# Kernel tuning notes

Measured on AMD Instinct MI355X. Metric: run time of the kernel, lower is better.

## Reference

```python
"""Interleaved hybrid decoder trunk: 4 pre-norm residual layers.

Layer i uses token mixer (i mod 3): 0 = dilated sliding-window attention (LongNet-style
mixture of dilations, T5 relative bias), 1 = multi-scale causal pooling mixer (PoolFormer
style), 2 = chunked causal spatial-gating MLP (gMLP style). Each mixer is followed by a
SwiGLU FFN and a gated per-layer input embedding (Gemma-3n style). Final RMSNorm.

Inputs:  x (BATCH, SEQ, D_MODEL), p (DEPTH, BATCH, SEQ, 256), plus parameters.
Output:  (BATCH, SEQ, D_MODEL).
"""
import jax, jax.numpy as jnp
from jax import lax
import numpy as np

D_MODEL = 1024
BATCH = 4
SEQ = 8192
DEPTH = 4

N_MIXERS = 3
A_DILATIONS = (1, 4, 16)
A_GROUPS = 3
A_HEADS_PER_GROUP = 8
A_HEAD_DIM = 64
A_GROUP_WIDTH = A_HEADS_PER_GROUP * A_HEAD_DIM
A_STEPS = 128
A_BLOCK = 128
A_HEADS_TOTAL = A_GROUPS * A_HEADS_PER_GROUP
REL_BUCKETS = 32
REL_MAX_EXACT = REL_BUCKETS // 2
REL_MAX_DIST = 2048
B_WINDOWS = (2, 4, 8, 16)
B_GROUPS = 4
B_GROUP_WIDTH = D_MODEL // B_GROUPS
C_CHUNK = 128
C_GROUPS = 4
C_GROUP_WIDTH = D_MODEL // C_GROUPS
FFN_HIDDEN = -(-8 * D_MODEL // (3 * 256)) * 256
PLE_DIM = 256
N_A = (DEPTH + 2) // 3
N_B = (DEPTH + 1) // 3
N_C = DEPTH // 3
EPS = 1e-6
NEG = -1e30


def rmsnorm(x, g):
    xf = x.astype(jnp.float32)
    y = xf * lax.rsqrt(jnp.mean(xf * xf, axis=-1, keepdims=True) + EPS)
    return (y * g.astype(jnp.float32)).astype(x.dtype)


def t5_bucket(n):
    nf = np.maximum(n, 1).astype(np.float32)
    large = REL_MAX_EXACT + (np.log(nf / REL_MAX_EXACT) / np.log(REL_MAX_DIST / REL_MAX_EXACT)
                             * (REL_BUCKETS - REL_MAX_EXACT)).astype(np.int32)
    large = np.minimum(large, REL_BUCKETS - 1)
    return np.where(n < REL_MAX_EXACT, n, large).astype(np.int32)


def rel_bias_block(table_g, d):
    i = np.arange(A_BLOCK)[:, None]
    j = np.arange(2 * A_BLOCK)[None, :]
    rel = A_BLOCK + i - j
    valid = (rel >= 0) & (rel <= A_STEPS)
    bucket = t5_bucket(np.where(valid, rel, 0) * d)
    bias = jnp.transpose(table_g[bucket], (2, 0, 1))
    return bias, valid


def banded_branch(q, k, v, bias, valid):
    N, L, H, Dh = q.shape
    nb = -(-L // A_BLOCK)
    Lp = nb * A_BLOCK
    pad = ((0, 0), (0, Lp - L), (0, 0), (0, 0))
    qb, kb, vb = [jnp.pad(t, pad).reshape(N, nb, A_BLOCK, H, Dh) for t in (q, k, v)]

    def with_prev(t):
        prev = jnp.pad(t, ((0, 0), (1, 0), (0, 0), (0, 0), (0, 0)))[:, :-1]
        return jnp.concatenate([prev, t], axis=2)

    kk, vv = with_prev(kb), with_prev(vb)
    s = jnp.einsum('nbqhd,nbkhd->nhbqk', qb, kk).astype(jnp.float32) * (Dh ** -0.5)
    s = s + bias[:, None].astype(jnp.float32)
    key_pos = (np.arange(nb)[:, None, None] * A_BLOCK + np.arange(2 * A_BLOCK)[None, None, :] - A_BLOCK)
    mask = valid[None] & (key_pos >= 0)
    s = jnp.where(mask, s, NEG)
    m = jnp.max(s, axis=-1, keepdims=True)
    e = jnp.exp(s - m)
    den = jnp.sum(e, axis=-1, keepdims=True)
    o = jnp.einsum('nhbqk,nbkhd->nbqhd', (e / den).astype(v.dtype), vv)
    lse = (m + jnp.log(den))[..., 0]
    o = o.reshape(N, Lp, H, Dh)[:, :L]
    lse = jnp.transpose(lse, (0, 2, 3, 1)).reshape(N, Lp, H)[:, :L]
    return o, lse


def mixer_dilated(h, w_qkv, w_o, rel_table):
    B, S, _ = h.shape
    H, Dh = A_HEADS_PER_GROUP, A_HEAD_DIM
    qkv = (h @ w_qkv).reshape(B, S, 3, A_GROUPS, H, Dh)
    outs, lses = [], []
    for g, d in enumerate(A_DILATIONS):
        L = S // d

        def to_phase(t):
            return t.reshape(B, L, d, H, Dh).transpose(0, 2, 1, 3, 4).reshape(B * d, L, H, Dh)

        q, k, v = (to_phase(qkv[:, :, c, g]) for c in range(3))
        bias, valid = rel_bias_block(rel_table[:, g * H:(g + 1) * H], d)
        o, lse = banded_branch(q, k, v, bias, valid)
        outs.append(o.reshape(B, d, L, H, Dh).transpose(0, 2, 1, 3, 4).reshape(B, S, H, Dh))
        lses.append(lse.reshape(B, d, L, H).transpose(0, 2, 1, 3).reshape(B, S, H))
    w = jax.nn.softmax(jnp.stack(lses), axis=0)
    o = jnp.einsum('gbsh,gbshd->bshd', w, jnp.stack(outs).astype(jnp.float32))
    return o.reshape(B, S, A_GROUP_WIDTH).astype(h.dtype) @ w_o


def mixer_pool(h, w_in, w_grp, scale, w_out):
    B, S, _ = h.shape
    y = (h @ w_in).reshape(B, S, B_GROUPS, B_GROUP_WIDTH)
    pos = jnp.arange(1, S + 1, dtype=jnp.float32)[:, None]
    pooled = []
    for g, win in enumerate(B_WINDOWS):
        yg = y[:, :, g].astype(jnp.float32)
        c = jnp.cumsum(yg, axis=1)
        c_prev = jnp.pad(c, ((0, 0), (win, 0), (0, 0)))[:, :S]
        mean = (c - c_prev) / jnp.minimum(pos, win)
        pooled.append(mean - yg)
    z = jnp.stack(pooled, axis=2).astype(h.dtype)
    z = jnp.einsum('bsgc,gce->bsge', z, w_grp).reshape(B, S, D_MODEL) * scale
    return z @ w_out


def mixer_sgu(h, w_in, v_gain, w_s, b_s, w_out):
    B, S, _ = h.shape
    z = jax.nn.gelu(h @ w_in)
    u, v = jnp.split(z, 2, axis=-1)
    vf = v.astype(jnp.float32)
    mu = jnp.mean(vf, axis=-1, keepdims=True)
    var = jnp.mean(jnp.square(vf - mu), axis=-1, keepdims=True)
    vn = ((vf - mu) * lax.rsqrt(var + EPS) * v_gain.astype(jnp.float32)).astype(h.dtype)
    vn = vn.reshape(B, S // C_CHUNK, C_CHUNK, C_GROUPS, C_GROUP_WIDTH)
    wm = w_s * jnp.tril(jnp.ones((C_CHUNK, C_CHUNK), w_s.dtype))
    sp = jnp.einsum('gts,bnsgc->bntgc', wm, vn) + jnp.transpose(b_s)[:, :, None]
    out = u * sp.reshape(B, S, D_MODEL)
    return out @ w_out


def swiglu(h, w_gate, w_up, w_down):
    return (jax.nn.silu(h @ w_gate) * (h @ w_up)) @ w_down


def setup_inputs(seed: int = 0) -> dict:
    key = jax.random.key(seed)
    ks = jax.random.split(key, 24)
    f32 = jnp.float32

    def w(k, shape, fan_in):
        return jax.random.normal(k, shape, f32) * (fan_in ** -0.5)

    def gain(k, shape):
        return 1.0 + 0.1 * jax.random.normal(k, shape, f32)

    return {
        'x': jax.random.normal(ks[0], (BATCH, SEQ, D_MODEL), f32),
        'p': jax.random.normal(ks[1], (DEPTH, BATCH, SEQ, PLE_DIM), f32),
        'rel_table': 0.3 * jax.random.normal(ks[2], (REL_BUCKETS, A_HEADS_TOTAL), f32),
        'norm_mix': gain(ks[3], (DEPTH, D_MODEL)),
        'norm_ffn': gain(ks[4], (DEPTH, D_MODEL)),
        'norm_ple': gain(ks[5], (DEPTH, D_MODEL)),
        'final_norm': gain(ks[6], (D_MODEL,)),
        'a_w_qkv': w(ks[7], (N_A, D_MODEL, 3 * A_GROUPS * A_GROUP_WIDTH), D_MODEL),
        'a_w_o': w(ks[8], (N_A, A_GROUP_WIDTH, D_MODEL), A_GROUP_WIDTH),
        'b_w_in': w(ks[9], (N_B, D_MODEL, D_MODEL), D_MODEL),
        'b_w_grp': w(ks[10], (N_B, B_GROUPS, B_GROUP_WIDTH, B_GROUP_WIDTH), B_GROUP_WIDTH),
        'b_scale': gain(ks[11], (N_B, D_MODEL)),
        'b_w_out': w(ks[12], (N_B, D_MODEL, D_MODEL), D_MODEL),
        'c_w_in': w(ks[13], (N_C, D_MODEL, 2 * D_MODEL), D_MODEL),
        'c_v_gain': gain(ks[14], (N_C, D_MODEL)),
        'c_w_s': w(ks[15], (N_C, C_GROUPS, C_CHUNK, C_CHUNK), C_CHUNK),
        'c_b_s': gain(ks[16], (N_C, C_GROUPS, C_CHUNK)),
        'c_w_out': w(ks[17], (N_C, D_MODEL, D_MODEL), D_MODEL),
        'ffn_w_gate': w(ks[18], (DEPTH, D_MODEL, FFN_HIDDEN), D_MODEL),
        'ffn_w_up': w(ks[19], (DEPTH, D_MODEL, FFN_HIDDEN), D_MODEL),
        'ffn_w_down': w(ks[20], (DEPTH, FFN_HIDDEN, D_MODEL), FFN_HIDDEN),
        'ple_w_gate': w(ks[21], (DEPTH, D_MODEL, D_MODEL), D_MODEL),
        'ple_w_proj': w(ks[22], (DEPTH, PLE_DIM, D_MODEL), PLE_DIM),
    }


def reference(x, p, rel_table, norm_mix, norm_ffn, norm_ple, final_norm,
              a_w_qkv, a_w_o, b_w_in, b_w_grp, b_scale, b_w_out,
              c_w_in, c_v_gain, c_w_s, c_b_s, c_w_out,
              ffn_w_gate, ffn_w_up, ffn_w_down, ple_w_gate, ple_w_proj):
    h = x
    for i in range(DEPTH):
        hn = rmsnorm(h, norm_mix[i])
        kind, j = i % N_MIXERS, i // N_MIXERS
        if kind == 0:
            y = mixer_dilated(hn, a_w_qkv[j], a_w_o[j], rel_table)
        elif kind == 1:
            y = mixer_pool(hn, b_w_in[j], b_w_grp[j], b_scale[j], b_w_out[j])
        else:
            y = mixer_sgu(hn, c_w_in[j], c_v_gain[j], c_w_s[j], c_b_s[j], c_w_out[j])
        h = h + y
        h = h + swiglu(rmsnorm(h, norm_ffn[i]), ffn_w_gate[i], ffn_w_up[i], ffn_w_down[i])
        gate = jax.nn.sigmoid(rmsnorm(h, norm_ple[i]) @ ple_w_gate[i])
        h = h + (p[i] @ ple_w_proj[i]) * gate
    return rmsnorm(h, final_norm)
```

## Files before the change

kernel.hip:

```cpp
#include <hip/hip_runtime.h>
#include <hip/hip_cooperative_groups.h>
#include <cstdio>
#include <cstdint>
namespace cg = cooperative_groups;

#ifndef MK_PER_PHASE
#define MK_PER_PHASE 0
#endif

#define LAS __attribute__((address_space(3)))
typedef unsigned short bf16_t;
typedef short bf16x8 __attribute__((ext_vector_type(8)));
typedef short s16x4 __attribute__((ext_vector_type(4)));
typedef float f32x4 __attribute__((ext_vector_type(4)));
typedef float f32x2 __attribute__((ext_vector_type(2)));
typedef unsigned u32x4 __attribute__((ext_vector_type(4)));
typedef unsigned u32x2 __attribute__((ext_vector_type(2)));

constexpr int D = 1024, BATCH = 4, SEQ = 8192, M = BATCH * SEQ, DEPTH = 4;
constexpr int NQKV = 4608, FF = 2816, PLE = 256;
constexpr float EPS = 1e-6f;
constexpr float LOG2E = 1.4426950408889634f;

__device__ __forceinline__ unsigned cvt_pk_bf16(float lo, float hi) { unsigned r; asm volatile("v_cvt_pk_bf16_f32 %0, %1, %2" : "=v"(r) : "v"(lo), "v"(hi)); return r; }
// ... 314 lines not shown
        else { f32x4* o = (f32x4*)(outf + (size_t)m * D) + lane;
#pragma unroll
            for (int j = 0; j < 4; ++j) o[64 * j] = v[j] * rstd * gv[j]; }
    }
}
__device__ __forceinline__ void final_rows(const bf16_t* hb, const float* g, float* outf, int gw, int NGW, int lane) {
    f32x4 gv[4];
#pragma unroll
    for (int j = 0; j < 4; ++j) gv[j] = ((const f32x4*)g)[64 * j + lane];
    for (int m0 = gw; m0 < M; m0 += 4 * NGW) {
        u32x2 w[4][4];
#pragma unroll
        for (int r = 0; r < 4; ++r) { const int m = m0 + r * NGW < M ? m0 + r * NGW : M - 1; const u32x2* xr = (const u32x2*)(hb + (size_t)m * D) + lane;
#pragma unroll
            for (int j = 0; j < 4; ++j) w[r][j] = xr[64 * j]; }
#pragma unroll
        for (int r = 0; r < 4; ++r) { const int m = m0 + r * NGW; f32x4 v[4]; float s = 0.f;
#pragma unroll
            for (int j = 0; j < 4; ++j) { v[j] = (f32x4){bf_lo(w[r][j].x), bf_hi(w[r][j].x), bf_lo(w[r][j].y), bf_hi(w[r][j].y)}; s += (v[j].x * v[j].x + v[j].y * v[j].y) + (v[j].z * v[j].z + v[j].w * v[j].w); }
            const float rstd = 1.0f / sqrtf(wave_sum(s) * (1.0f / D) + EPS);
            if (m < M) { f32x4* o = (f32x4*)(outf + (size_t)m * D) + lane;
#pragma unroll
                for (int j = 0; j < 4; ++j) o[64 * j] = v[j] * rstd * gv[j]; } }
    }
}
__device__ __forceinline__ void convert_p(const float* p, bf16_t* pb, int gtid, int NT) {
    const size_t n8 = (size_t)M * PLE / 8;
    for (size_t i0 = gtid; i0 < n8; i0 += (size_t)4 * NT) {
        f32x4 a[4], b[4];
#pragma unroll
        for (int r = 0; r < 4; ++r) { const size_t i = i0 + (size_t)r * NT < n8 ? i0 + (size_t)r * NT : n8 - 1; a[r] = ((const f32x4*)p)[2 * i]; b[r] = ((const f32x4*)p)[2 * i + 1]; }
#pragma unroll
        for (int r = 0; r < 4; ++r) { const size_t i = i0 + (size_t)r * NT; if (i < n8) { u32x4 w; w.x = cvt_pk_bf16(a[r].x, a[r].y); w.y = cvt_pk_bf16(a[r].z, a[r].w); w.z = cvt_pk_bf16(b[r].x, b[r].y); w.w = cvt_pk_bf16(b[r].z, b[r].w); ((u32x4*)pb)[i] = w; } }
    }
}

constexpr int ATT_K = 0, ATT_V = 49152, ATT_LUT = 98304;
__device__ __forceinline__ int kswz(int row) { return (((row >> 1) & 3) << 1) | ((row >> 3) & 1); }
struct AttnGeom { int g, h, d, qt, N0, qcol; size_t tok0; };
__device__ __forceinline__ AttnGeom attn_geom(int unit) {
    AttnGeom a; const int idx = unit & 1023, rest = idx >> 3, b = rest >> 5, wq = rest & 31;
    a.g = unit >> 10; a.h = idx & 7; const int sh = 2 * a.g, tpp = 32 >> sh; a.d = 1 << sh;
    const int r = wq / tpp; a.qt = wq % tpp; a.N0 = a.qt * 256; a.tok0 = (size_t)b * SEQ + r; a.qcol = a.g * 512 + a.h * 64; return a;
}
__device__ __forceinline__ void attn_fetch(const bf16_t* QKV, const AttnGeom& a, int tid, u32x4 (&kr)[6], u32x4 (&vr)[6], bf16x8 (&qf)[2][2]) {
    const int lane = tid & 63, w = tid >> 6, fr = lane & 15, G = lane >> 4;
#pragma unroll
    for (int i = 0; i < 6; ++i) { const int ix = tid + 512 * i, row = ix >> 3, ch = ix & 7; int step = a.N0 - 128 + row; step = step < 0 ? 0 : step;
        const bf16_t* rp = QKV + (a.tok0 + (size_t)step * a.d) * NQKV + a.qcol + ch * 8; kr[i] = *(const u32x4*)(rp + 1536); vr[i] = *(const u32x4*)(rp + 3072); }
#pragma unroll
    for (int qi = 0; qi < 2; ++qi) { const bf16_t* qp = QKV + (a.tok0 + (size_t)(a.N0 + 32 * w + 16 * qi + fr) * a.d) * NQKV + a.qcol + 8 * G;
        qf[qi][0] = *(const bf16x8*)qp; qf[qi][1] = *(const bf16x8*)(qp + 32); }
}
__device__ __forceinline__ void attn_phase(bf16_t* QKV, bf16_t* OG, float* LSE, const float* rel_table, LAS unsigned char* lds, int bx, int Gd, int tid) {
    const int lane = tid & 63, w = __builtin_amdgcn_readfirstlane(tid >> 6), fr = lane & 15, G = lane >> 4;
    {   int bk[9]; float tv[9];
#pragma unroll
        for (int k = 0; k < 9; ++k) { const int e = tid + 512 * k, gh = e / 192, rel = e - gh * 192 - 31; const int rc = rel < 0 ? 0 : (rel > 128 ? 128 : rel); bk[k] = (int)c_bucket[gh >> 3][rc] * 24 + gh; }
#pragma unroll
        for (int k = 0; k < 9; ++k) tv[k] = rel_table[bk[k]];
#pragma unroll
        for (int k = 0; k < 9; ++k) { const int e = tid + 512 * k, gh = e / 192, rel = e - gh * 192 - 31; ((LAS float*)(lds + ATT_LUT))[e] = (rel >= 0 && rel <= 128) ? tv[k] * LOG2E : -1e30f; }
    }
    u32x4 kr[6], vr[6]; bf16x8 qn[2][2];
    int unit = bx; AttnGeom a = attn_geom(unit);
    if (unit < 3072) attn_fetch(QKV, a, tid, kr, vr, qn);
    const float c1 = 0.125f * LOG2E;
    const int q4 = fr >> 2, p4 = fr & 3;
    for (; unit < 3072; unit += Gd) {
#pragma unroll
        for (int i = 0; i < 6; ++i) { const int ix = tid + 512 * i, row = ix >> 3, ch = ix & 7; const bool neg = (a.N0 - 128 + row) < 0;
            const u32x4 z = (u32x4){0u, 0u, 0u, 0u};
            *(LAS u32x4*)(lds + ATT_K + row * 128 + ((ch ^ kswz(row)) * 16)) = neg ? z : kr[i];
            { const int yv = (row >> 1) & 3; u32x4 vv = neg ? z : vr[i]; if (yv & 1) vv = (u32x4){vv.z, vv.w, vv.x, vv.y};
              *(LAS u32x4*)(lds + ATT_V + row * 128 + (ch >> 1) * 32 + (((ch & 1) ^ (yv >> 1)) * 16)) = vv; } }
        bf16x8 qf[2][2];
#pragma unroll
        for (int qi = 0; qi < 2; ++qi) { qf[qi][0] = qn[qi][0]; qf[qi][1] = qn[qi][1]; }
        const AttnGeom c = a;
        lds_barrier();
        { const int nu = unit + Gd; if (nu < 3072) { a = attn_geom(nu); attn_fetch(QKV, a, tid, kr, vr, qn); } }
        f32x4 O[2][4]; float mrun[2], lsum[2];
#pragma unroll
        for (int qi = 0; qi < 2; ++qi) { mrun[qi] = -1e29f; lsum[qi] = 0.f;
#pragma unroll
            for (int cc = 0; cc < 4; ++cc) O[qi][cc] = (f32x4){0.f, 0.f, 0.f, 0.f}; }
        const LAS float* lut = (const LAS float*)(lds + ATT_LUT) + (c.g * 8 + c.h) * 192;
#pragma unroll 1
        for (int c5 = 0; c5 < 5; ++c5) {
            const int kbase = 32 * w + 32 * c5;
            bf16x8 kf[2][2];
#pragma unroll
            for (int kt = 0; kt < 2; ++kt) { const int row = kbase + 16 * kt + fr;
#pragma unroll
                for (int s2 = 0; s2 < 2; ++s2) kf[kt][s2] = *(const LAS bf16x8*)(lds + ATT_K + row * 128 + (((G + 4 * s2) ^ kswz(row)) * 16)); }
            bf16x8 vf[4];
#pragma unroll
            for (int cc = 0; cc < 4; ++cc) {
                const int r0 = kbase + 4 * G + q4, r1 = r0 + 16;
                const s16x4 lo = __builtin_bit_cast(s16x4, __builtin_amdgcn_ds_read_tr16_b64_v4i16((LAS s16x4*)(lds + ATT_V + r0 * 128 + p4 * 32 + ((cc ^ ((r0 >> 1) & 3)) * 8))));
                const s16x4 hi = __builtin_bit_cast(s16x4, __builtin_amdgcn_ds_read_tr16_b64_v4i16((LAS s16x4*)(lds + ATT_V + r1 * 128 + p4 * 32 + ((cc ^ ((r1 >> 1) & 3)) * 8))));
                vf[cc] = (bf16x8){lo[0], lo[1], lo[2], lo[3], hi[0], hi[1], hi[2], hi[3]}; }
            const bool edge = (c.qt == 0) && (kbase < 128);
#pragma unroll
            for (int qi = 0; qi < 2; ++qi) {
                f32x4 S[2];
#pragma unroll
                for (int kt = 0; kt < 2; ++kt) { S[kt] = __builtin_amdgcn_mfma_f32_16x16x32_bf16(kf[kt][0], qf[qi][0], (f32x4){0.f, 0.f, 0.f, 0.f}, 0, 0, 0);
                    S[kt] = __builtin_amdgcn_mfma_f32_16x16x32_bf16(kf[kt][1], qf[qi][1], S[kt], 0, 0, 0); }
                float mx = -1e30f;
#pragma unroll
                for (int kt = 0; kt < 2; ++kt)
#pragma unroll
                    for (int i = 0; i < 4; ++i) { const int li = 159 + 16 * qi + fr - 4 * G - 32 * c5 - 16 * kt - i;
                        float sv = S[kt][i] * c1 + lut[li];
                        if (edge && (kbase + 16 * kt + 4 * G + i) < 128) sv = -1e30f;
                        S[kt][i] = sv; mx = fmaxf(mx, sv); }
                mx = fmaxf(mx, __shfl_xor(mx, 16)); mx = fmaxf(mx, __shfl_xor(mx, 32));
                const float mnew = fmaxf(mrun[qi], mx), alpha = fast_exp2(mrun[qi] - mnew); mrun[qi] = mnew;
                float ps = 0.f;
#pragma unroll
                for (int kt = 0; kt < 2; ++kt)
#pragma unroll
                    for (int i = 0; i < 4; ++i) { const float p = fast_exp2(S[kt][i] - mnew); S[kt][i] = p; ps += p; }
                lsum[qi] = lsum[qi] * alpha + ps;
                u32x4 pw; pw.x = cvt_pk_bf16(S[0][0], S[0][1]); pw.y = cvt_pk_bf16(S[0][2], S[0][3]); pw.z = cvt_pk_bf16(S[1][0], S[1][1]); pw.w = cvt_pk_bf16(S[1][2], S[1][3]);
                const bf16x8 pf = __builtin_bit_cast(bf16x8, pw);
#pragma unroll
                for (int cc = 0; cc < 4; ++cc) { O[qi][cc] = O[qi][cc] * alpha; O[qi][cc] = __builtin_amdgcn_mfma_f32_16x16x32_bf16(vf[cc], pf, O[qi][cc], 0, 0, 0); }
            }
        }
#pragma unroll
        for (int qi = 0; qi < 2; ++qi) {
            float l = lsum[qi]; l += __shfl_xor(l, 16); l += __shfl_xor(l, 32);
            const float inv = 1.0f / l;
            const size_t tok = c.tok0 + (size_t)(c.N0 + 32 * w + 16 * qi + fr) * c.d;
            bf16_t* op = OG + ((size_t)unit * 256 + (32 * w + 16 * qi + fr)) * 64 + 16 * G;
#pragma unroll
            for (int hh = 0; hh < 2; ++hh) { u32x4 o; o.x = cvt_pk_bf16(O[qi][2 * hh][0] * inv, O[qi][2 * hh][1] * inv); o.y = cvt_pk_bf16(O[qi][2 * hh][2] * inv, O[qi][2 * hh][3] * inv);
                o.z = cvt_pk_bf16(O[qi][2 * hh + 1][0] * inv, O[qi][2 * hh + 1][1] * inv); o.w = cvt_pk_bf16(O[qi][2 * hh + 1][2] * inv, O[qi][2 * hh + 1][3] * inv); *(u32x4*)(op + 8 * hh) = o; }
            if (G == 0) LSE[(tok * 3 + c.g) * 8 + c.h] = mrun[qi] + __log2f(l);
        }
        lds_barrier();
    }
}
__device__ __forceinline__ void attn_combine(bf16_t* QKV, const bf16_t* OG, const float* LSE, int gtid, int NT) {
    for (int ix0 = gtid; ix0 < M * 64; ix0 += 4 * NT) {
        float l[4][3]; u32x4 a[4][3];
#pragma unroll
        for (int r = 0; r < 4; ++r) { const int ix = ix0 + r * NT < M * 64 ? ix0 + r * NT : M * 64 - 1; const int tok = ix >> 6, h = (ix >> 3) & 7, ch = ix & 7;
            const int bb = tok >> 13, t = tok & (SEQ - 1);
#pragma unroll
            for (int g = 0; g < 3; ++g) { l[r][g] = LSE[((size_t)tok * 3 + g) * 8 + h];
                const int sh = 2 * g, rr = t & ((1 << sh) - 1), n = t >> sh, unit = g * 1024 + ((bb * 32 + (rr * (32 >> sh) + (n >> 8))) * 8 + h);
                a[r][g] = *(const u32x4*)(OG + ((size_t)unit * 256 + (n & 255)) * 64 + ch * 8); } }
#pragma unroll
        for (int r = 0; r < 4; ++r) { const int ix = ix0 + r * NT; const int tok = ix >> 6, h = (ix >> 3) & 7, ch = ix & 7;
            const float mx = fmaxf(l[r][0], fmaxf(l[r][1], l[r][2])); float w0 = fast_exp2(l[r][0] - mx), w1 = fast_exp2(l[r][1] - mx), w2 = fast_exp2(l[r][2] - mx); const float inv = 1.0f / (w0 + w1 + w2); w0 *= inv; w1 *= inv; w2 *= inv;
            u32x4 o;
#pragma unroll
            for (int j = 0; j < 4; ++j) { const float lo = w0 * bf_lo(a[r][0][j]) + w1 * bf_lo(a[r][1][j]) + w2 * bf_lo(a[r][2][j]), hi = w0 * bf_hi(a[r][0][j]) + w1 * bf_hi(a[r][1][j]) + w2 * bf_hi(a[r][2][j]); o[j] = cvt_pk_bf16(lo, hi); }
            if (ix < M * 64) *(u32x4*)(QKV + (size_t)tok * NQKV + 1536 + h * 64 + ch * 8) = o; }
    }
}

template <int WIN> __device__ __forceinline__ void pool_strip(const bf16_t* Y, bf16_t* Z, int t0, int col) {
    const int spos0 = t0 & (SEQ - 1);
    u32x4 r[WIN + 7];
#pragma unroll
    for (int i = 0; i < WIN + 7; ++i) { const int rel = i - (WIN - 1); const bool ok = spos0 + rel >= 0; const int tok = ok ? t0 + rel : t0;
        r[i] = *(const u32x4*)(Y + (size_t)tok * D + col); if (!ok) r[i] = (u32x4){0u, 0u, 0u, 0u}; }
    float S[8];
#pragma unroll
    for (int c = 0; c < 8; ++c) S[c] = 0.f;
#pragma unroll
    for (int i = 0; i < WIN - 1; ++i)
#pragma unroll
        for (int c = 0; c < 4; ++c) { S[2 * c] += bf_lo(r[i][c]); S[2 * c + 1] += bf_hi(r[i][c]); }
#pragma unroll
    for (int j = 0; j < 8; ++j) { const u32x4 y = r[WIN - 1 + j];
#pragma unroll
        for (int c = 0; c < 4; ++c) { S[2 * c] += bf_lo(y[c]); S[2 * c + 1] += bf_hi(y[c]); }
        const int n = (spos0 + j + 1) < WIN ? (spos0 + j + 1) : WIN; const float inv = 1.0f / (float)n; u32x4 o;
#pragma unroll
        for (int c = 0; c < 4; ++c) o[c] = cvt_pk_bf16(S[2 * c] * inv - bf_lo(y[c]), S[2 * c + 1] * inv - bf_hi(y[c]));
        *(u32x4*)(Z + (size_t)(t0 + j) * D + col) = o;
        const u32x4 q = r[j];
#pragma unroll
        for (int c = 0; c < 4; ++c) { S[2 * c] -= bf_lo(q[c]); S[2 * c + 1] -= bf_hi(q[c]); } }
}
__device__ __forceinline__ void pool_phase(const bf16_t* Y, bf16_t* Z, int gw, int NGW, int lane) {
    for (int it = gw; it < (M / 16) * 4; it += NGW) { const int g = it & 3, sp = it >> 2; const int t0 = (sp * 2 + (lane >> 5)) * 8, col = g * 256 + (lane & 31) * 8;
        if (g == 0) pool_strip<2>(Y, Z, t0, col); else if (g == 1) pool_strip<4>(Y, Z, t0, col); else if (g == 2) pool_strip<8>(Y, Z, t0, col); else pool_strip<16>(Y, Z, t0, col); }
}

constexpr int SG_VN = 0, SG_WM = 65536, SG_ST = 98304;
__device__ __forceinline__ void sgu_unit(const bf16_t* Zc, bf16_t* Gt, const float* vgain, const float* w_s, const float* b_s, LAS unsigned char* lds, int chunk, int tid) {
    const int lane = tid & 63, w = __builtin_amdgcn_readfirstlane(tid >> 6), fr = lane & 15, G = lane >> 4;
    const size_t t0 = (size_t)chunk * 128;
    LAS float* st = (LAS float*)(lds + SG_ST);
    for (int i0 = 0; i0 < 16; i0 += 4) {
        u32x4 a[4], b2[4];
#pragma unroll
        for (int r = 0; r < 4; ++r) { const u32x4* vp = (const u32x4*)(Zc + (t0 + 16 * w + i0 + r) * 2048 + 1024) + lane; a[r] = vp[0]; b2[r] = vp[64]; }
#pragma unroll
        for (int r = 0; r < 4; ++r) { const int t = 16 * w + i0 + r; float x[16];
#pragma unroll
            for (int j = 0; j < 4; ++j) { x[2 * j] = bf_lo(a[r][j]); x[2 * j + 1] = bf_hi(a[r][j]); x[8 + 2 * j] = bf_lo(b2[r][j]); x[9 + 2 * j] = bf_hi(b2[r][j]); }
// ... 26 lines not shown
        lds_barrier();
        f32x4 acc[2][8];
#pragma unroll
        for (int ct = 0; ct < 2; ++ct)
#pragma unroll
            for (int tt = 0; tt < 8; ++tt) acc[ct][tt] = (f32x4){0.f, 0.f, 0.f, 0.f};
        const int q4 = fr >> 2, p4 = fr & 3;
#pragma unroll
        for (int sc = 0; sc < 4; ++sc) {
            bf16x8 af[2];
#pragma unroll
            for (int ct = 0; ct < 2; ++ct) { const int r0 = 32 * sc + 8 * G + q4, r1 = r0 + 4, u32 = 2 * w + ct;
                const int sw0 = (r0 & 3) | (((r0 >> 3) & 1) << 2), sw1 = (r1 & 3) | (((r1 >> 3) & 1) << 2);
                const s16x4 lo = __builtin_bit_cast(s16x4, __builtin_amdgcn_ds_read_tr16_b64_v4i16((LAS s16x4*)(lds + SG_VN + r0 * 512 + ((u32 ^ sw0) * 32) + 8 * p4)));
                const s16x4 hi = __builtin_bit_cast(s16x4, __builtin_amdgcn_ds_read_tr16_b64_v4i16((LAS s16x4*)(lds + SG_VN + r1 * 512 + ((u32 ^ sw1) * 32) + 8 * p4)));
                af[ct] = (bf16x8){lo[0], lo[1], lo[2], lo[3], hi[0], hi[1], hi[2], hi[3]}; }
#pragma unroll
            for (int tt = 0; tt < 8; ++tt) { const int t = 16 * tt + fr; const bf16x8 bfr = *(const LAS bf16x8*)(lds + SG_WM + t * 256 + (((4 * sc + G) ^ (t & 15)) * 16));
#pragma unroll
                for (int ct = 0; ct < 2; ++ct) acc[ct][tt] = __builtin_amdgcn_mfma_f32_16x16x32_bf16(af[ct], bfr, acc[ct][tt], 0, 0, 0); }
        }
#pragma unroll
        for (int tt = 0; tt < 8; ++tt) { const int t = 16 * tt + fr; const float bs = b_s[g * 128 + t];
#pragma unroll
            for (int ct = 0; ct < 2; ++ct) { const int c = g * 256 + 32 * w + 16 * ct + 4 * G; const u32x2 uu = *(const u32x2*)(Zc + (t0 + t) * 2048 + c);
                u32x2 o; o.x = cvt_pk_bf16(bf_lo(uu.x) * (acc[ct][tt][0] + bs), bf_hi(uu.x) * (acc[ct][tt][1] + bs)); o.y = cvt_pk_bf16(bf_lo(uu.y) * (acc[ct][tt][2] + bs), bf_hi(uu.y) * (acc[ct][tt][3] + bs));
                *(u32x2*)(Gt + (t0 + t) * 1024 + c) = o; } }
        lds_barrier();
    }
}

#define XB_TMO      128
#define XB_XCNT(j)  (256  + 64 * (j))
#define XB_XSUB(j)  (1280 + 64 * (j))
#define XB_XGEN(j)  (2304 + 64 * (j))
#define XB_TOP      3328
#define XB_TOPGEN   3392
#define XCD_BAR_WORDS 3456
#define XB_SPIN_CAP (1u << 18)

__device__ __forceinline__ unsigned xb_ld(unsigned* p)              { return __hip_atomic_load(p, __ATOMIC_RELAXED, __HIP_MEMORY_SCOPE_AGENT); }
__device__ __forceinline__ unsigned xb_add(unsigned* p, unsigned v) { return __hip_atomic_fetch_add(p, v, __ATOMIC_RELAXED, __HIP_MEMORY_SCOPE_AGENT); }
__device__ __forceinline__ unsigned xb_xcc_id() { return (unsigned)__builtin_amdgcn_s_getreg((3 << 11) | 20) & 0xFu; }
#define XB_SPIN(cond, bar) do { unsigned _sp = 0; while (cond) { __builtin_amdgcn_s_sleep(1); \
    if ((++_sp & 255u) == 0u) { if (xb_ld(&(bar)[XB_TMO])) break; if (_sp > XB_SPIN_CAP) { atomicAdd(&(bar)[XB_TMO], 1u); break; } } } } while (0)

struct XcdBarrier {
    unsigned* bar; unsigned x;
    volatile LAS unsigned* st;
};

__device__ __forceinline__ XcdBarrier xcd_barrier_post(unsigned* bar, volatile LAS unsigned* st) {
    XcdBarrier b; b.bar = bar; b.x = xb_xcc_id(); b.st = st;
    if (threadIdx.x == 0) (void)xb_add(&bar[XB_XCNT(b.x)], 1u);
    return b;
}
__device__ __forceinline__ void xcd_barrier_complete(unsigned* bar, unsigned x, unsigned& nloc, unsigned& nx) {
    const unsigned G = gridDim.x * gridDim.y * gridDim.z;
    unsigned sum, cnt, mine, sp = 0u;
    for (;;) {
        sum = 0u; cnt = 0u; mine = 0u;
#pragma unroll
        for (unsigned j = 0; j < 16; ++j) { const unsigned c = xb_ld(&bar[XB_XCNT(j)]); sum += c; cnt += (c > 0u) ? 1u : 0u; mine = (j == x) ? c : mine; }
        if (sum == G) break;
        __builtin_amdgcn_s_sleep(1);
        if ((++sp & 255u) == 0u) { if (xb_ld(&bar[XB_TMO])) break; if (sp > XB_SPIN_CAP) { atomicAdd(&bar[XB_TMO], 1u); break; } }
    }
    nloc = mine > 0u ? mine : 1u; nx = cnt > 0u ? cnt : 1u;
}

__device__ __forceinline__ void xcd_barrier(const XcdBarrier& b) {
    asm volatile("s_waitcnt vmcnt(0)" ::: "memory");
    __syncthreads();
    if (threadIdx.x == 0) {
        unsigned* bar = b.bar;
        __builtin_amdgcn_s_waitcnt(0);
        unsigned nloc = b.st[0], nx = b.st[1];
        if (nloc == 0u) { xcd_barrier_complete(bar, b.x, nloc, nx); b.st[0] = nloc; b.st[1] = nx; }
        const unsigned old = xb_add(&bar[XB_XSUB(b.x)], 1u);
        const unsigned gen = old / nloc;
        if (old + 1u == (gen + 1u) * nloc) {
            __builtin_amdgcn_fence(__ATOMIC_RELEASE, "agent");
            asm volatile("s_waitcnt vmcnt(0)" ::: "memory");
            const unsigned og = xb_add(&bar[XB_TOP], 1u);
            const unsigned tg = og / nx;
            if (og + 1u == (tg + 1u) * nx) xb_add(&bar[XB_TOPGEN], 1u);
            else XB_SPIN(xb_ld(&bar[XB_TOPGEN]) == tg, bar);
            __builtin_amdgcn_fence(__ATOMIC_ACQUIRE, "agent");
            xb_add(&bar[XB_XGEN(b.x)], 1u);
            asm volatile("s_waitcnt vmcnt(0)" ::: "memory");
        } else {
            XB_SPIN(xb_ld(&bar[XB_XGEN(b.x)]) == gen, bar);
            __builtin_amdgcn_fence(__ATOMIC_ACQUIRE, "agent");
            asm volatile("s_waitcnt vmcnt(0)" ::: "memory");
        }
    }
    __syncthreads();
}

__device__ __forceinline__ void x_rows(const float* x, bf16_t* xb, pg8::ssq_t* ssq, int gw, int NGW, int lane) {
    for (int m0 = gw; m0 < M; m0 += 4 * NGW) {
        f32x4 v[4][4];
#pragma unroll
        for (int r = 0; r < 4; ++r) { const int m = m0 + r * NGW < M ? m0 + r * NGW : M - 1; const f32x4* xr = (const f32x4*)(x + (size_t)m * D) + lane;
#pragma unroll
            for (int j = 0; j < 4; ++j) v[r][j] = xr[64 * j]; }
#pragma unroll
        for (int r = 0; r < 4; ++r) { const int m = m0 + r * NGW; float s = 0.f;
#pragma unroll
            for (int j = 0; j < 4; ++j) s += (v[r][j].x * v[r][j].x + v[r][j].y * v[r][j].y) + (v[r][j].z * v[r][j].z + v[r][j].w * v[r][j].w);
            s = wave_sum(s);
            if (m < M) { u32x2* o8 = (u32x2*)(xb + (size_t)m * D) + lane;
#pragma unroll
                for (int j = 0; j < 4; ++j) { u32x2 w; w.x = cvt_pk_bf16(v[r][j].x, v[r][j].y); w.y = cvt_pk_bf16(v[r][j].z, v[r][j].w); o8[64 * j] = w; }
                if (lane == 0) ssq[m] = (pg8::ssq_t)(s * pg8::SSQ_SCALE); } }
    }
}

__global__ void __launch_bounds__(512, 2) fwd_kernel(Args args) {
    extern __shared__ __attribute__((aligned(16))) unsigned char lds_raw[];
    LAS unsigned char* lds = (LAS unsigned char*)lds_raw;
    if (threadIdx.x < 16) ((LAS unsigned*)(lds + 131072))[threadIdx.x] = 0u;
    __syncthreads();
    XcdBarrier xbar; xbar.bar = (unsigned*)(args.ws + WS_BAR); xbar.x = 0; xbar.st = (volatile LAS unsigned*)(lds + 131072);
    for (int ph = args.ph_lo; ph < args.ph_hi; ++ph) {
        const __attribute__((address_space(4))) Args* ap = (const __attribute__((address_space(4))) Args*)__builtin_amdgcn_kernarg_segment_ptr(); asm volatile("" : "+s"(ap));
        int tid = threadIdx.x; asm volatile("" : "+v"(tid));
        const int lane = tid & 63, wave = __builtin_amdgcn_readfirstlane(tid >> 6);
        int Gd = gridDim.x, bx = blockIdx.x; asm volatile("" : "+s"(Gd), "+s"(bx));
        const int gw = bx * 8 + wave, NGW = Gd * 8, gtid = bx * 512 + tid, NT = Gd * 512;
        unsigned char* ws = ap->ws; asm volatile("" : "+s"(ws)); ws = as_global(ws);
        bf16_t* PBF = (bf16_t*)(ws + WS_PBF); float* LSE = (float*)(ws + WS_LSE); bf16_t* BIG = (bf16_t*)(ws + WS_BIG);
        pg8::ssq_t* SSQ = (pg8::ssq_t*)(ws + WS_SSQ);
        float* H = as_global(ap->out);
        const int type = c_prog[ph][0], layer = c_prog[ph][1];
        bf16_t* HBin = (bf16_t*)(ws + (c_hb_in[layer] ? WS_X1 : WS_X0)); bf16_t* HBmid = (bf16_t*)(ws + (c_hb_mid[layer] ? WS_X1 : WS_X0)); bf16_t* HBoth = (bf16_t*)(ws + (c_hb_mid[layer] ? WS_X0 : WS_X1));
        pg8::Gemm gm{nullptr, nullptr, M, 0, 0, 0, 0, 0}; int epi = -1; bf16_t* ob = nullptr; int ldc = 0; const pg8::ssq_t* ssq_in = SSQ + (size_t)13 * M; pg8::ssq_t* ssq_out = nullptr; bf16_t* hbo = nullptr; const bf16_t* hbase = nullptr;
        bool second = false; bool conv_p = false;
        switch (type) {
#ifndef DIS_PRO
        case PT_PRO: {
            if (bx == 0 && ph == 0) for (int i = tid; i < XCD_BAR_WORDS; i += 512) ((unsigned*)(ws + WS_BAR))[i] = 0u;
            unsigned cz = 0u, co = 1073740750u; asm volatile("" : "+v"(cz), "+v"(co));
            for (int i = gtid; i < 12 * M / 2; i += NT) ((u32x4*)(SSQ + M))[i] = (u32x4){cz, cz, cz, cz};
            for (int i = gtid; i < M / 2; i += NT) ((u32x4*)(SSQ + (size_t)13 * M))[i] = (u32x4){co, cz, co, cz};
            XposeCtx X{(LAS float*)(lds + wave * 16384), gw, NGW, lane, 0u};
            for (int j = 0; j < 2; ++j) {
                transpose_matrix<true>(X, as_global(ap->in[I_AQKV]) + (size_t)j * D * NQKV, D, NQKV, (bf16_t*)(ws + WS_WQKV) + (size_t)j * NQKV * D, 0, 0, as_global(ap->in[I_NMIX]) + (j ? 3 : 0) * D);
                transpose_matrix<false>(X, as_global(ap->in[I_AO]) + (size_t)j * 512 * D, 512, D, (bf16_t*)(ws + WS_WO) + (size_t)j * D * 512, 0, 0, nullptr);
            }
            transpose_matrix<true>(X, as_global(ap->in[I_BIN]), D, D, (bf16_t*)(ws + WS_BIN), 0, 0, as_global(ap->in[I_NMIX]) + 1 * D);
            for (int g = 0; g < 4; ++g) transpose_matrix<false>(X, as_global(ap->in[I_BGRP]) + (size_t)g * 65536, 256, 256, (bf16_t*)(ws + WS_BGRP), g * 256, 0, nullptr);
            transpose_matrix<true>(X, as_global(ap->in[I_BOUT]), D, D, (bf16_t*)(ws + WS_BOUT), 0, 0, as_global(ap->in[I_BSCALE]));
            transpose_matrix<true>(X, as_global(ap->in[I_CIN]), D, 2048, (bf16_t*)(ws + WS_CIN), 0, 0, as_global(ap->in[I_NMIX]) + 2 * D);
            transpose_matrix<false>(X, as_global(ap->in[I_COUT]), D, D, (bf16_t*)(ws + WS_COUT), 0, 0, nullptr);
            for (int i = 0; i < DEPTH; ++i) {
                transpose_matrix<true>(X, as_global(ap->in[I_FG]) + (size_t)i * D * FF, D, FF, (bf16_t*)(ws + WS_WGU) + (size_t)i * 2 * FF * D, 0, 1, as_global(ap->in[I_NFFN]) + i * D);
                transpose_matrix<true>(X, as_global(ap->in[I_FU]) + (size_t)i * D * FF, D, FF, (bf16_t*)(ws + WS_WGU) + (size_t)i * 2 * FF * D, 0, 2, as_global(ap->in[I_NFFN]) + i * D);
                transpose_matrix<false>(X, as_global(ap->in[I_FD]) + (size_t)i * FF * D, FF, D, (bf16_t*)(ws + WS_WDN) + (size_t)i * D * FF, 0, 0, nullptr);
                transpose_matrix<true>(X, as_global(ap->in[I_PG]) + (size_t)i * D * D, D, D, (bf16_t*)(ws + WS_WPG) + (size_t)i * D * D, 0, 0, as_global(ap->in[I_NPLE]) + i * D);
                transpose_matrix<false>(X, as_global(ap->in[I_PP]) + (size_t)i * PLE * D, PLE, D, (bf16_t*)(ws + WS_WPP) + (size_t)i * D * PLE, 0, 0, nullptr);
            }
            x_rows(as_global(ap->in[I_X]), (bf16_t*)(ws + WS_X0), SSQ, gw, NGW, lane);
            convert_p(as_global(ap->in[I_P]), PBF, gtid, NT);
        } break;
#endif
        case PT_FINAL: final_rows((const bf16_t*)(ws + WS_X1), as_global(ap->in[I_FNORM]), H, gw, NGW, lane); break;
        case PT_QKV: gm.A = HBin; gm.Bt = (bf16_t*)(ws + WS_WQKV) + (size_t)(layer / 3) * NQKV * D; gm.N = NQKV; gm.K = D; gm.lda = D; gm.ldb = D; epi = 0; ob = BIG; ldc = NQKV; ssq_in = SSQ + (size_t)(3 * layer) * M; conv_p = layer > 0; break;
#ifndef DIS_ATTN
        case PT_ATTN: attn_phase(BIG, (bf16_t*)H, LSE, as_global(ap->in[I_REL]), lds, bx, Gd, tid); break;
#endif
        case PT_COMB: attn_combine(BIG, (const bf16_t*)H, LSE, gtid, NT); break;
        case PT_WO: gm.A = BIG + 1536; gm.Bt = (bf16_t*)(ws + WS_WO) + (size_t)(layer / 3) * D * 512; gm.N = D; gm.K = 512; gm.lda = NQKV; gm.ldb = 512; epi = 3; hbo = HBmid; ssq_out = SSQ + (size_t)(3 * layer + 1) * M; hbase = HBin; break;
        case PT_BIN: gm.A = HBin; gm.Bt = (bf16_t*)(ws + WS_BIN); gm.N = D; gm.K = D; gm.lda = D; gm.ldb = D; epi = 0; ob = BIG; ldc = D; ssq_in = SSQ + (size_t)(3 * layer) * M; conv_p = true; break;
        case PT_POOL: pool_phase(BIG, BIG + (size_t)M * D, gw, NGW, lane); break;
        case PT_BGRP: gm.A = BIG + (size_t)M * D; gm.Bt = (bf16_t*)(ws + WS_BGRP); gm.N = D; gm.K = 256; gm.lda = D; gm.ldb = 256; gm.apn = 256; epi = 0; ob = BIG + (size_t)2 * M * D; ldc = D; break;
        case PT_BOUT: gm.A = BIG + (size_t)2 * M * D; gm.Bt = (bf16_t*)(ws + WS_BOUT); gm.N = D; gm.K = D; gm.lda = D; gm.ldb = D; epi = 3; hbo = HBmid; ssq_out = SSQ + (size_t)(3 * layer + 1) * M; hbase = HBin; break;
        case PT_CIN: gm.A = HBin; gm.Bt = (bf16_t*)(ws + WS_CIN); gm.N = 2048; gm.K = D; gm.lda = D; gm.ldb = D; epi = 1; ob = BIG; ldc = 2048; ssq_in = SSQ + (size_t)(3 * layer) * M; conv_p = true; break;
#ifndef DIS_SGU
        case PT_SGU: for (int u = bx; u < M / 128; u += Gd) sgu_unit(BIG, BIG + (size_t)M * 2048, as_global(ap->in[I_CVG]), as_global(ap->in[I_CWS]), as_global(ap->in[I_CBS]), lds, u, tid); break;
#endif
        case PT_COUT: gm.A = BIG + (size_t)M * 2048; gm.Bt = (bf16_t*)(ws + WS_COUT); gm.N = D; gm.K = D; gm.lda = D; gm.ldb = D; epi = 3; hbo = HBmid; ssq_out = SSQ + (size_t)(3 * layer + 1) * M; hbase = HBin; break;
        case PT_GU: gm.A = HBmid; gm.Bt = (bf16_t*)(ws + WS_WGU) + (size_t)layer * 2 * FF * D; gm.N = 2 * FF; gm.K = D; gm.lda = D; gm.ldb = D; epi = 2; ob = BIG; ldc = FF; ssq_in = SSQ + (size_t)(3 * layer + 1) * M; break;
        case PT_DOWN: gm.A = BIG; gm.Bt = (bf16_t*)(ws + WS_WDN) + (size_t)layer * D * FF; gm.N = D; gm.K = FF; gm.lda = FF; gm.ldb = FF; epi = 3; hbo = HBmid; ssq_out = SSQ + (size_t)(3 * layer + 2) * M; second = true; hbase = HBmid; break;
        case PT_PGATE: gm.A = HBmid; gm.Bt = (bf16_t*)(ws + WS_WPG) + (size_t)layer * D * D; gm.N = D; gm.K = D; gm.lda = D; gm.ldb = D; epi = 4; ssq_in = SSQ + (size_t)(3 * layer + 2) * M; ssq_out = SSQ + (size_t)(3 * layer + 3) * M; break;
        default: break;
        }
#ifndef DIS_GEMM
        if (epi >= 0) {
            pg8::StaticOrder S; S.init(M, gm.N, Gd, bx);
#ifdef ONLY_EPI
            if (epi != ONLY_EPI) epi = 99;
#endif
            if (epi == 99) {} else
            if (epi == 0) { pg8::EpiBf16<0> E{ob, ldc, ssq_in}; pg8::gemm_phase<pg8::EpiBf16<0>, true>(lds, gm, S, E, tid); }
            else if (epi == 1) { pg8::EpiBf16<1> E{ob, ldc, ssq_in}; pg8::gemm_phase<pg8::EpiBf16<1>, true>(lds, gm, S, E, tid); }
            else if (epi == 2) { pg8::EpiSwiGLU E{ob, ldc, ssq_in}; pg8::gemm_phase<pg8::EpiSwiGLU, true>(lds, gm, S, E, tid); }
            else if (epi == 3) { pg8::EpiRes E{hbase, hbo, ssq_out}; pg8::gemm_phase<pg8::EpiRes, false>(lds, gm, S, E, tid); }
            else { pg8::EpiPle E{HBmid, HBoth, ssq_in, ssq_out}; pg8::gemm_phase<pg8::EpiPle, false>(lds, gm, S, E, tid); }
        }
        if (second) {
            pg8::Gemm g2{PBF, (bf16_t*)(ws + WS_WPP) + (size_t)layer * D * PLE, M, D, PLE, PLE, PLE, 0};
            pg8::StaticOrder S; S.init(M, D, Gd, bx);
            pg8::EpiBf16<0> E{HBoth, D, SSQ + (size_t)13 * M}; pg8::gemm_phase<pg8::EpiBf16<0>, true>(lds, g2, S, E, tid);
        }
#endif
        if (conv_p) convert_p(as_global(ap->in[I_P]) + (size_t)layer * M * PLE, PBF, gtid, NT);
        if (ph + 1 < args.ph_hi) {
            if (ph == 0) { cg::this_grid().sync(); xbar = xcd_barrier_post((unsigned*)(args.ws + WS_BAR), (volatile LAS unsigned*)(lds + 131072)); }
            else xcd_barrier(xbar);
        }
    }
}

extern "C" void kernel_launch(void* const* d_in, const int* in_sizes, int n_in, void* d_out, int out_size, void* d_ws, size_t ws_size, hipStream_t stream) {
    static int grid = 0;
    if (grid == 0) {
        if (n_in != 23 || out_size != M * D || ws_size < WS_END) { fprintf(stderr, "kernel_launch: unexpected problem (n_in %d, out %d, ws %zu < %zu)\n", n_in, out_size, ws_size, (size_t)WS_END); grid = -1; return; }
        int dev = 0, cus = 0, per_cu = 0;
        hipGetDevice(&dev); hipDeviceGetAttribute(&cus, hipDeviceAttributeMultiprocessorCount, dev);
        if (hipFuncSetAttribute((const void*)fwd_kernel, hipFuncAttributeMaxDynamicSharedMemorySize, LDS_BYTES) != hipSuccess) { fprintf(stderr, "kernel_launch: hipFuncSetAttribute failed\n"); grid = -1; return; }
        if (hipOccupancyMaxActiveBlocksPerMultiprocessor(&per_cu, (const void*)fwd_kernel, 512, LDS_BYTES) != hipSuccess || per_cu < 1) { fprintf(stderr, "kernel_launch: occupancy query says %d blocks/CU\n", per_cu); per_cu = 1; }
        (void)hipGetLastError();
        grid = cus;
    }
    if (grid < 0) return;
    Args a{};
    for (int i = 0; i < 23; ++i) a.in[i] = (const float*)d_in[i];
    a.out = (float*)d_out; a.ws = (unsigned char*)d_ws;
#if MK_PER_PHASE
    for (int ph = 0; ph < NPHASE; ++ph) { a.ph_lo = ph; a.ph_hi = ph + 1; hipLaunchKernelGGL(fwd_kernel, dim3(grid), dim3(512), LDS_BYTES, stream, a); }
#else
    a.ph_lo = 0; a.ph_hi = NPHASE;
    void* kargs[] = {&a};
    hipError_t e = hipLaunchCooperativeKernel((const void*)fwd_kernel, dim3(grid), dim3(512), kargs, LDS_BYTES, stream);
    if (e != hipSuccess) fprintf(stderr, "cooperative launch failed: %s (grid %d)\n", hipGetErrorString(e), grid);
#endif
}
```

Measured before the change: 4.343 ms.

## Write attention partials in place in QKV, remap GEMM tiles per XCD, use local barriers

Attention outputs are now written straight into the Q columns of the QKV buffer, with a re-swizzled V LDS layout, so the combine step reads contiguous per-token data instead of a separate scratch buffer with scattered unit indexing. GEMM tile order is remapped from each block's per-XCD arrival rank plus its XCD id, so each XCD owns a consistent set of tiles across phases. This lets the GU→DOWN phase transitions use a cheaper XCD-local barrier instead of a device-wide one. It depends on a census check that blocks are spread uniformly over 8 XCDs with grid 256. If that check is wrong, the local barrier could break cross-XCD data dependencies.

```diff
diff --git a/kernel.hip b/kernel.hip
--- a/kernel.hip
+++ b/kernel.hip
@@ -390,7 +390,7 @@
     for (int qi = 0; qi < 2; ++qi) { const bf16_t* qp = QKV + (a.tok0 + (size_t)(a.N0 + 32 * w + 16 * qi + fr) * a.d) * NQKV + a.qcol + 8 * G;
         qf[qi][0] = *(const bf16x8*)qp; qf[qi][1] = *(const bf16x8*)(qp + 32); }
 }
-__device__ __forceinline__ void attn_phase(bf16_t* QKV, bf16_t* OG, float* LSE, const float* rel_table, LAS unsigned char* lds, int bx, int Gd, int tid) {
+__device__ __forceinline__ void attn_phase(bf16_t* QKV, float* LSE, const float* rel_table, LAS unsigned char* lds, int bx, int Gd, int tid) {
     const int lane = tid & 63, w = __builtin_amdgcn_readfirstlane(tid >> 6), fr = lane & 15, G = lane >> 4;
     {   int bk[9]; float tv[9];
 #pragma unroll
@@ -410,8 +410,7 @@
         for (int i = 0; i < 6; ++i) { const int ix = tid + 512 * i, row = ix >> 3, ch = ix & 7; const bool neg = (a.N0 - 128 + row) < 0;
             const u32x4 z = (u32x4){0u, 0u, 0u, 0u};
             *(LAS u32x4*)(lds + ATT_K + row * 128 + ((ch ^ kswz(row)) * 16)) = neg ? z : kr[i];
-            { const int yv = (row >> 1) & 3; u32x4 vv = neg ? z : vr[i]; if (yv & 1) vv = (u32x4){vv.z, vv.w, vv.x, vv.y};
-              *(LAS u32x4*)(lds + ATT_V + row * 128 + (ch >> 1) * 32 + (((ch & 1) ^ (yv >> 1)) * 16)) = vv; } }
+            *(LAS u32x4*)(lds + ATT_V + row * 128 + ((((ch >> 1) ^ ((row >> 1) & 3)) * 32) + (ch & 1) * 16)) = neg ? z : vr[i]; }
         bf16x8 qf[2][2];
 #pragma unroll
         for (int qi = 0; qi < 2; ++qi) { qf[qi][0] = qn[qi][0]; qf[qi][1] = qn[qi][1]; }
@@ -436,8 +435,8 @@
 #pragma unroll
             for (int cc = 0; cc < 4; ++cc) {
                 const int r0 = kbase + 4 * G + q4, r1 = r0 + 16;
-                const s16x4 lo = __builtin_bit_cast(s16x4, __builtin_amdgcn_ds_read_tr16_b64_v4i16((LAS s16x4*)(lds + ATT_V + r0 * 128 + p4 * 32 + ((cc ^ ((r0 >> 1) & 3)) * 8))));
-                const s16x4 hi = __builtin_bit_cast(s16x4, __builtin_amdgcn_ds_read_tr16_b64_v4i16((LAS s16x4*)(lds + ATT_V + r1 * 128 + p4 * 32 + ((cc ^ ((r1 >> 1) & 3)) * 8))));
+                const s16x4 lo = __builtin_bit_cast(s16x4, __builtin_amdgcn_ds_read_tr16_b64_v4i16((LAS s16x4*)(lds + ATT_V + r0 * 128 + ((cc ^ ((r0 >> 1) & 3)) * 32) + 8 * p4)));
+                const s16x4 hi = __builtin_bit_cast(s16x4, __builtin_amdgcn_ds_read_tr16_b64_v4i16((LAS s16x4*)(lds + ATT_V + r1 * 128 + ((cc ^ ((r1 >> 1) & 3)) * 32) + 8 * p4)));
                 vf[cc] = (bf16x8){lo[0], lo[1], lo[2], lo[3], hi[0], hi[1], hi[2], hi[3]}; }
             const bool edge = (c.qt == 0) && (kbase < 128);
 #pragma unroll
@@ -473,25 +472,22 @@
             float l = lsum[qi]; l += __shfl_xor(l, 16); l += __shfl_xor(l, 32);
             const float inv = 1.0f / l;
             const size_t tok = c.tok0 + (size_t)(c.N0 + 32 * w + 16 * qi + fr) * c.d;
-            bf16_t* op = OG + ((size_t)unit * 256 + (32 * w + 16 * qi + fr)) * 64 + 16 * G;
-#pragma unroll
-            for (int hh = 0; hh < 2; ++hh) { u32x4 o; o.x = cvt_pk_bf16(O[qi][2 * hh][0] * inv, O[qi][2 * hh][1] * inv); o.y = cvt_pk_bf16(O[qi][2 * hh][2] * inv, O[qi][2 * hh][3] * inv);
-                o.z = cvt_pk_bf16(O[qi][2 * hh + 1][0] * inv, O[qi][2 * hh + 1][1] * inv); o.w = cvt_pk_bf16(O[qi][2 * hh + 1][2] * inv, O[qi][2 * hh + 1][3] * inv); *(u32x4*)(op + 8 * hh) = o; }
+            bf16_t* op = QKV + tok * NQKV + c.qcol + 4 * G;
+#pragma unroll
+            for (int cc = 0; cc < 4; ++cc) { u32x2 o; o.x = cvt_pk_bf16(O[qi][cc][0] * inv, O[qi][cc][1] * inv); o.y = cvt_pk_bf16(O[qi][cc][2] * inv, O[qi][cc][3] * inv); *(u32x2*)(op + 16 * cc) = o; }
             if (G == 0) LSE[(tok * 3 + c.g) * 8 + c.h] = mrun[qi] + __log2f(l);
         }
         lds_barrier();
     }
 }
-__device__ __forceinline__ void attn_combine(bf16_t* QKV, const bf16_t* OG, const float* LSE, int gtid, int NT) {
+__device__ __forceinline__ void attn_combine(bf16_t* QKV, const float* LSE, int gtid, int NT) {
     for (int ix0 = gtid; ix0 < M * 64; ix0 += 4 * NT) {
         float l[4][3]; u32x4 a[4][3];
 #pragma unroll
         for (int r = 0; r < 4; ++r) { const int ix = ix0 + r * NT < M * 64 ? ix0 + r * NT : M * 64 - 1; const int tok = ix >> 6, h = (ix >> 3) & 7, ch = ix & 7;
-            const int bb = tok >> 13, t = tok & (SEQ - 1);
-#pragma unroll
-            for (int g = 0; g < 3; ++g) { l[r][g] = LSE[((size_t)tok * 3 + g) * 8 + h];
-                const int sh = 2 * g, rr = t & ((1 << sh) - 1), n = t >> sh, unit = g * 1024 + ((bb * 32 + (rr * (32 >> sh) + (n >> 8))) * 8 + h);
-                a[r][g] = *(const u32x4*)(OG + ((size_t)unit * 256 + (n & 255)) * 64 + ch * 8); } }
+            const bf16_t* qp = QKV + (size_t)tok * NQKV + h * 64 + ch * 8;
+#pragma unroll
+            for (int g = 0; g < 3; ++g) { l[r][g] = LSE[((size_t)tok * 3 + g) * 8 + h]; a[r][g] = *(const u32x4*)(qp + 512 * g); } }
 #pragma unroll
         for (int r = 0; r < 4; ++r) { const int ix = ix0 + r * NT; const int tok = ix >> 6, h = (ix >> 3) & 7, ch = ix & 7;
             const float mx = fmaxf(l[r][0], fmaxf(l[r][1], l[r][2])); float w0 = fast_exp2(l[r][0] - mx), w1 = fast_exp2(l[r][1] - mx), w2 = fast_exp2(l[r][2] - mx); const float inv = 1.0f / (w0 + w1 + w2); w0 *= inv; w1 *= inv; w2 *= inv;
@@ -624,7 +620,7 @@
 
 __device__ __forceinline__ XcdBarrier xcd_barrier_post(unsigned* bar, volatile LAS unsigned* st) {
     XcdBarrier b; b.bar = bar; b.x = xb_xcc_id(); b.st = st;
-    if (threadIdx.x == 0) (void)xb_add(&bar[XB_XCNT(b.x)], 1u);
+    if (threadIdx.x == 0) st[2] = xb_add(&bar[XB_XCNT(b.x)], 1u);
     return b;
 }
 __device__ __forceinline__ void xcd_barrier_complete(unsigned* bar, unsigned x, unsigned& nloc, unsigned& nx) {
@@ -639,6 +635,28 @@
         if ((++sp & 255u) == 0u) { if (xb_ld(&bar[XB_TMO])) break; if (sp > XB_SPIN_CAP) { atomicAdd(&bar[XB_TMO], 1u); break; } }
     }
     nloc = mine > 0u ? mine : 1u; nx = cnt > 0u ? cnt : 1u;
+}
+__device__ __forceinline__ unsigned xcd_census_uniform(unsigned* bar, unsigned nloc) {
+    unsigned ok = 1u;
+#pragma unroll
+    for (unsigned j = 0; j < 16; ++j) { const unsigned c = xb_ld(&bar[XB_XCNT(j)]); if (c != (j < 8u ? nloc : 0u)) ok = 0u; }
+    return ok;
+}
+#define XB_LSUB(j)  (4096 + 64 * (j))
+#define XB_LGEN(j)  (5120 + 64 * (j))
+#define XB_ALL_WORDS 6144
+__device__ __forceinline__ void xcd_local_barrier(const XcdBarrier& b) {
+    asm volatile("s_waitcnt vmcnt(0)" ::: "memory");
+    __syncthreads();
+    if (threadIdx.x == 0) {
+        unsigned* bar = b.bar; const unsigned nloc = b.st[0];
+        const unsigned old = xb_add(&bar[XB_LSUB(b.x)], 1u), gen = old / nloc;
+        if (old + 1u == (gen + 1u) * nloc) xb_add(&bar[XB_LGEN(b.x)], 1u);
+        else XB_SPIN(xb_ld(&bar[XB_LGEN(b.x)]) == gen, bar);
+        __builtin_amdgcn_fence(__ATOMIC_ACQUIRE, "agent");
+        asm volatile("s_waitcnt vmcnt(0)" ::: "memory");
+    }
+    __syncthreads();
 }
 
 __device__ __forceinline__ void xcd_barrier(const XcdBarrier& b) {
@@ -648,7 +666,7 @@
         unsigned* bar = b.bar;
         __builtin_amdgcn_s_waitcnt(0);
         unsigned nloc = b.st[0], nx = b.st[1];
-        if (nloc == 0u) { xcd_barrier_complete(bar, b.x, nloc, nx); b.st[0] = nloc; b.st[1] = nx; }
+        if (nloc == 0u) { xcd_barrier_complete(bar, b.x, nloc, nx); b.st[0] = nloc; b.st[1] = nx; b.st[3] = xcd_census_uniform(bar, nloc); }
         const unsigned old = xb_add(&bar[XB_XSUB(b.x)], 1u);
         const unsigned gen = old / nloc;
         if (old + 1u == (gen + 1u) * nloc) {
@@ -712,7 +730,7 @@
         switch (type) {
 #ifndef DIS_PRO
         case PT_PRO: {
-            if (bx == 0 && ph == 0) for (int i = tid; i < XCD_BAR_WORDS; i += 512) ((unsigned*)(ws + WS_BAR))[i] = 0u;
+            if (bx == 0 && ph == 0) for (int i = tid; i < XB_ALL_WORDS; i += 512) ((unsigned*)(ws + WS_BAR))[i] = 0u;
             unsigned cz = 0u, co = 1073740750u; asm volatile("" : "+v"(cz), "+v"(co));
             for (int i = gtid; i < 12 * M / 2; i += NT) ((u32x4*)(SSQ + M))[i] = (u32x4){cz, cz, cz, cz};
             for (int i = gtid; i < M / 2; i += NT) ((u32x4*)(SSQ + (size_t)13 * M))[i] = (u32x4){co, cz, co, cz};
@@ -740,9 +758,9 @@
         case PT_FINAL: final_rows((const bf16_t*)(ws + WS_X1), as_global(ap->in[I_FNORM]), H, gw, NGW, lane); break;
         case PT_QKV: gm.A = HBin; gm.Bt = (bf16_t*)(ws + WS_WQKV) + (size_t)(layer / 3) * NQKV * D; gm.N = NQKV; gm.K = D; gm.lda = D; gm.ldb = D; epi = 0; ob = BIG; ldc = NQKV; ssq_in = SSQ + (size_t)(3 * layer) * M; conv_p = layer > 0; break;
 #ifndef DIS_ATTN
-        case PT_ATTN: attn_phase(BIG, (bf16_t*)H, LSE, as_global(ap->in[I_REL]), lds, bx, Gd, tid); break;
+        case PT_ATTN: attn_phase(BIG, LSE, as_global(ap->in[I_REL]), lds, bx, Gd, tid); break;
 #endif
-        case PT_COMB: attn_combine(BIG, (const bf16_t*)H, LSE, gtid, NT); break;
+        case PT_COMB: attn_combine(BIG, LSE, gtid, NT); break;
         case PT_WO: gm.A = BIG + 1536; gm.Bt = (bf16_t*)(ws + WS_WO) + (size_t)(layer / 3) * D * 512; gm.N = D; gm.K = 512; gm.lda = NQKV; gm.ldb = 512; epi = 3; hbo = HBmid; ssq_out = SSQ + (size_t)(3 * layer + 1) * M; hbase = HBin; break;
         case PT_BIN: gm.A = HBin; gm.Bt = (bf16_t*)(ws + WS_BIN); gm.N = D; gm.K = D; gm.lda = D; gm.ldb = D; epi = 0; ob = BIG; ldc = D; ssq_in = SSQ + (size_t)(3 * layer) * M; conv_p = true; break;
         case PT_POOL: pool_phase(BIG, BIG + (size_t)M * D, gw, NGW, lane); break;
@@ -760,7 +778,9 @@
         }
 #ifndef DIS_GEMM
         if (epi >= 0) {
-            pg8::StaticOrder S; S.init(M, gm.N, Gd, bx);
+            int cv = bx;
+            { volatile LAS unsigned* st = (volatile LAS unsigned*)(lds + 131072); if (st[3] && Gd == 256) cv = (int)(st[2] * 8u + xbar.x); cv = __builtin_amdgcn_readfirstlane(cv); }
+            pg8::StaticOrder S; S.init(M, gm.N, Gd, cv);
 #ifdef ONLY_EPI
             if (epi != ONLY_EPI) epi = 99;
 #endif
@@ -773,14 +793,19 @@
         }
         if (second) {
             pg8::Gemm g2{PBF, (bf16_t*)(ws + WS_WPP) + (size_t)layer * D * PLE, M, D, PLE, PLE, PLE, 0};
-            pg8::StaticOrder S; S.init(M, D, Gd, bx);
+            int cv = bx; { volatile LAS unsigned* st = (volatile LAS unsigned*)(lds + 131072); if (st[3] && Gd == 256) cv = (int)(st[2] * 8u + xbar.x); cv = __builtin_amdgcn_readfirstlane(cv); }
+            pg8::StaticOrder S; S.init(M, D, Gd, cv);
             pg8::EpiBf16<0> E{HBoth, D, SSQ + (size_t)13 * M}; pg8::gemm_phase<pg8::EpiBf16<0>, true>(lds, g2, S, E, tid);
         }
 #endif
         if (conv_p) convert_p(as_global(ap->in[I_P]) + (size_t)layer * M * PLE, PBF, gtid, NT);
         if (ph + 1 < args.ph_hi) {
             if (ph == 0) { cg::this_grid().sync(); xbar = xcd_barrier_post((unsigned*)(args.ws + WS_BAR), (volatile LAS unsigned*)(lds + 131072)); }
-            else xcd_barrier(xbar);
+            else {
+                const volatile LAS unsigned* st = (const volatile LAS unsigned*)(lds + 131072);
+                const bool loc = (type == PT_GU || type == PT_DOWN) && st[3] != 0u && Gd == 256;
+                if (loc) xcd_local_barrier(xbar); else xcd_barrier(xbar);
+            }
         }
     }
 }
```

New measurement: 4.305 ms (median of 2 runs). Within noise of the previous version (-0.9%).
